# Performance work log

Measured on AMD Instinct MI355X. Metric: run time of the kernel, lower is better.

The kernel has to match this reference:

```python
"""Hybrid bidirectional encoder trunk (4 layers) applied to two request groups with shared weights.

Even layers: one combined input projection feeds (A) LongNet-style dilated sliding-window attention
(mixture of (window, dilation) = (128,1),(512,4),(2048,16), outputs mixed by softmax denominators,
partial rotary theta=5e5 on the first quarter of each head) and (B) grouped-query attention with
per-head RMS-normalised q/k and 2-D axial rotary over a GRID_W-wide token grid; the two outputs are
concatenated, multiplied by a SiLU gate path and sent through one output projection.
Odd layers: multi-scale centred mean pooling (windows 2,4,8,16 on four channel groups, minus the token),
per-group linear map, per-channel scale, SiLU gate, output projection.
Every layer: adaLN shift/scale from c before the mixer, sandwich RMSNorm, adaLN gate on the residual add.

Inputs:  x_prompt (BATCH, SEQ, D_MODEL), x_sample (DEC_BATCH, DEC_SEQ, D_MODEL),
         c_prompt (BATCH, D_MODEL), c_sample (DEC_BATCH, D_MODEL), weights.
Outputs: (y_prompt (BATCH, SEQ, D_MODEL), y_sample (DEC_BATCH, DEC_SEQ, D_MODEL)).
"""
import math
import jax, jax.numpy as jnp
from jax import lax

D_MODEL = 1024
BATCH = 16
SEQ = 4096
DEPTH = 4
DEC_BATCH = 4
DEC_SEQ = 4096

HEAD_DIM = 64
A_HEADS = 8
B_HEADS = 8
B_KV_HEADS = 2
A_WIDTH = A_HEADS * HEAD_DIM
B_WIDTH = B_HEADS * HEAD_DIM
B_KV_WIDTH = B_KV_HEADS * HEAD_DIM
MIX_WIDTH = A_WIDTH + B_WIDTH
ATTN_IN = 3 * A_WIDTH + B_WIDTH + 2 * B_KV_WIDTH + MIX_WIDTH
DILATED_PATTERNS = ((128, 1), (512, 4), (2048, 16))
ROPE_THETA = 500000.0
ROPE_DIM = HEAD_DIM // 4
AXIAL_THETA = 10000.0
GRID_W = 64
Q_BLOCK = 128
POOL_WINDOWS = (2, 4, 8, 16)
POOL_GROUPS = 4
POOL_WIDTH = D_MODEL
POOL_GROUP_DIM = POOL_WIDTH // POOL_GROUPS
NORM_EPS = 1e-6
NEG_INF = -1e30


def _rmsnorm(x, g):
    x32 = x.astype(jnp.float32)
    y = x32 * lax.rsqrt(jnp.mean(x32 * x32, axis=-1, keepdims=True) + NORM_EPS)
    return (y * g.astype(jnp.float32)).astype(x.dtype)


def _rope(x, pos, theta):
    r = x.shape[-1]
    inv = theta ** (-jnp.arange(0, r, 2, dtype=jnp.float32) / r)
    ang = pos.astype(jnp.float32)[:, None] * inv[None, :]
    cos = jnp.cos(ang)[:, None, :]
    sin = jnp.sin(ang)[:, None, :]
    x32 = x.astype(jnp.float32)
    x1, x2 = x32[..., : r // 2], x32[..., r // 2:]
    return jnp.concatenate([x1 * cos - x2 * sin, x1 * sin + x2 * cos], axis=-1).astype(x.dtype)


def _partial_rope(x, pos):
    return jnp.concatenate([_rope(x[..., :ROPE_DIM], pos, ROPE_THETA), x[..., ROPE_DIM:]], axis=-1)


def _axial_rope(x, row, col):
    half = HEAD_DIM // 2
    return jnp.concatenate([_rope(x[..., :half], row, AXIAL_THETA),
                            _rope(x[..., half:], col, AXIAL_THETA)], axis=-1)


def _banded_attention(q, k, v, radius):
    """Sliding-window attention |i-j| <= radius over (n, L, h, dh); returns normalised output and lse."""
    n, L, h, dh = q.shape
    blk = radius
    nb = -(-L // blk)
    lp = nb * blk
    qp = jnp.pad(q, ((0, 0), (0, lp - L), (0, 0), (0, 0))).reshape(n, nb, blk, h, dh)
    pad_k = ((0, 0), (blk, lp - L + blk), (0, 0), (0, 0))
    kb = jnp.pad(k, pad_k).reshape(n, nb + 2, blk, h, dh)
    vb = jnp.pad(v, pad_k).reshape(n, nb + 2, blk, h, dh)
    kw = jnp.concatenate([kb[:, :-2], kb[:, 1:-1], kb[:, 2:]], axis=2)
    vw = jnp.concatenate([vb[:, :-2], vb[:, 1:-1], vb[:, 2:]], axis=2)
    qpos = jnp.arange(lp).reshape(nb, blk)
    kpos = jnp.arange(nb)[:, None] * blk - blk + jnp.arange(3 * blk)[None, :]
    kp = kpos[:, None, :]
    valid = (jnp.abs(qpos[:, :, None] - kp) <= radius) & (kp >= 0) & (kp < L)
    s = jnp.einsum('nbqhd,nbkhd->nbhqk', qp, kw).astype(jnp.float32) / math.sqrt(dh)
    s = jnp.where(valid[None, :, None], s, NEG_INF)
    lse = jax.nn.logsumexp(s, axis=-1)
    p = jnp.exp(s - lse[..., None])
    o = jnp.einsum('nbhqk,nbkhd->nbqhd', p.astype(v.dtype), vw)
    o = o.reshape(n, lp, h, dh)[:, :L]
    lse = lse.transpose(0, 1, 3, 2).reshape(n, lp, h)[:, :L]
    return o, lse


def _dilated_window_attention(q, k, v):
    """LongNet mixture of dilations; keys gathered by stride via residue classes t mod d."""
    b, s, h, dh = q.shape
    outs, lses = [], []
    for window, dil in DILATED_PATTERNS:
        radius = window // (2 * dil)
        L = s // dil

        def to_res(t):
            return t.reshape(b, L, dil, h, dh).swapaxes(1, 2).reshape(b * dil, L, h, dh)

        o, lse = _banded_attention(to_res(q), to_res(k), to_res(v), radius)
        outs.append(o.reshape(b, dil, L, h, dh).swapaxes(1, 2).reshape(b, s, h, dh))
        lses.append(lse.reshape(b, dil, L, h).swapaxes(1, 2).reshape(b, s, h))
    wts = jax.nn.softmax(jnp.stack(lses), axis=0)
    out = jnp.einsum('pbsh,pbshd->bshd', wts, jnp.stack(outs).astype(jnp.float32))
    return out.astype(q.dtype)


def _blocked_gqa(q, k, v):
    """Bidirectional dense GQA swept in Q_BLOCK-query blocks. q (b,s,hq,dh), k/v (b,s,hkv,dh)."""
    b, s, hq, dh = q.shape
    hkv = k.shape[2]
    g = hq // hkv
    nb = s // Q_BLOCK
    qb = q.reshape(b, nb, Q_BLOCK, hkv, g, dh).transpose(1, 0, 2, 3, 4, 5)

    def one_block(qi):
        sc = jnp.einsum('bqhgd,bshd->bhgqs', qi, k).astype(jnp.float32) / math.sqrt(dh)
        p = jax.nn.softmax(sc, axis=-1)
        return jnp.einsum('bhgqs,bshd->bqhgd', p.astype(v.dtype), v)

    o = lax.map(one_block, qb)
    return o.transpose(1, 0, 2, 3, 4, 5).reshape(b, s, hq, dh)


def _attn_mixer(h, w_in, q_norm, k_norm, w_out):
    b, s, _ = h.shape
    proj = h @ w_in
    cuts = [A_WIDTH, 2 * A_WIDTH, 3 * A_WIDTH, 3 * A_WIDTH + B_WIDTH,
            3 * A_WIDTH + B_WIDTH + B_KV_WIDTH, 3 * A_WIDTH + B_WIDTH + 2 * B_KV_WIDTH]
    qa, ka, va, qb, kb, vb, gate = jnp.split(proj, cuts, axis=-1)
    pos = jnp.arange(s)
    qa = _partial_rope(qa.reshape(b, s, A_HEADS, HEAD_DIM), pos)
    ka = _partial_rope(ka.reshape(b, s, A_HEADS, HEAD_DIM), pos)
    va = va.reshape(b, s, A_HEADS, HEAD_DIM)
    oa = _dilated_window_attention(qa, ka, va).reshape(b, s, A_WIDTH)
    rows = s // GRID_W
    row = jnp.repeat(jnp.arange(rows), GRID_W)
    col = jnp.tile(jnp.arange(GRID_W), rows)
    qb = _axial_rope(_rmsnorm(qb.reshape(b, s, B_HEADS, HEAD_DIM), q_norm), row, col)
    kb = _axial_rope(_rmsnorm(kb.reshape(b, s, B_KV_HEADS, HEAD_DIM), k_norm), row, col)
    vb = vb.reshape(b, s, B_KV_HEADS, HEAD_DIM)
    ob = _blocked_gqa(qb, kb, vb).reshape(b, s, B_WIDTH)
    y = jnp.concatenate([oa, ob], axis=-1) * jax.nn.silu(gate)
    return y @ w_out


def _pool_mixer(h, w_in, w_grp, scale, w_out):
    b, s, _ = h.shape
    u, gate = jnp.split(h @ w_in, 2, axis=-1)
    u32 = u.astype(jnp.float32)
    cs = jnp.concatenate([jnp.zeros((b, 1, POOL_WIDTH), jnp.float32), jnp.cumsum(u32, axis=1)], axis=1)
    cs = cs.reshape(b, s + 1, POOL_GROUPS, POOL_GROUP_DIM)
    half = jnp.array(POOL_WINDOWS, dtype=jnp.int32) // 2
    t = jnp.arange(s, dtype=jnp.int32)[:, None]
    lo = jnp.clip(t - half[None, :], 0, s)
    hi = jnp.clip(t + half[None, :], 0, s)
    gidx = jnp.arange(POOL_GROUPS)[None, :]
    win_sum = cs[:, hi, gidx] - cs[:, lo, gidx]
    cnt = (hi - lo).astype(jnp.float32)[None, :, :, None]
    pooled = win_sum / cnt - u32.reshape(b, s, POOL_GROUPS, POOL_GROUP_DIM)
    mixed = jnp.einsum('bsgc,gcd->bsgd', pooled.astype(h.dtype), w_grp)
    mixed = mixed * scale.reshape(POOL_GROUPS, POOL_GROUP_DIM)
    y = mixed.reshape(b, s, POOL_WIDTH) * jax.nn.silu(gate)
    return y @ w_out


def _trunk(x, c, ada_w, ada_b, pre_norm, post_norm, attn_w_in, attn_q_norm, attn_k_norm,
           attn_w_out, pool_w_in, pool_w_grp, pool_scale, pool_w_out):
    for l in range(DEPTH):
        i = l // 2
        mod = jax.nn.silu(c) @ ada_w[l] + ada_b[l]
        shift, scl, gate = jnp.split(mod[:, None, :], 3, axis=-1)
        h = _rmsnorm(x, pre_norm[l]) * (1.0 + scl) + shift
        if l % 2 == 0:
            m = _attn_mixer(h, attn_w_in[i], attn_q_norm[i], attn_k_norm[i], attn_w_out[i])
        else:
            m = _pool_mixer(h, pool_w_in[i], pool_w_grp[i], pool_scale[i], pool_w_out[i])
        x = x + gate * _rmsnorm(m, post_norm[l])
    return x


def setup_inputs(seed: int = 0) -> dict:
    key = jax.random.key(seed)
    ks = jax.random.split(key, 20)
    n_attn = (DEPTH + 1) // 2
    n_pool = DEPTH // 2
    f32 = jnp.float32
    nrm = lambda k, shp: jax.random.normal(k, shp, f32)
    return {
        'x_prompt': nrm(ks[0], (BATCH, SEQ, D_MODEL)),
        'x_sample': nrm(ks[1], (DEC_BATCH, DEC_SEQ, D_MODEL)),
        'c_prompt': nrm(ks[2], (BATCH, D_MODEL)),
        'c_sample': nrm(ks[3], (DEC_BATCH, D_MODEL)),
        'ada_w': nrm(ks[4], (DEPTH, D_MODEL, 3 * D_MODEL)) * (0.3 * D_MODEL ** -0.5),
        'ada_b': nrm(ks[5], (DEPTH, 3 * D_MODEL)) * 0.01,
        'pre_norm': 1.0 + 0.05 * nrm(ks[6], (DEPTH, D_MODEL)),
        'post_norm': 1.0 + 0.05 * nrm(ks[7], (DEPTH, D_MODEL)),
        'attn_w_in': nrm(ks[8], (n_attn, D_MODEL, ATTN_IN)) * D_MODEL ** -0.5,
        'attn_q_norm': 1.0 + 0.05 * nrm(ks[9], (n_attn, HEAD_DIM)),
        'attn_k_norm': 1.0 + 0.05 * nrm(ks[10], (n_attn, HEAD_DIM)),
        'attn_w_out': nrm(ks[11], (n_attn, MIX_WIDTH, D_MODEL)) * MIX_WIDTH ** -0.5,
        'pool_w_in': nrm(ks[12], (n_pool, D_MODEL, 2 * POOL_WIDTH)) * D_MODEL ** -0.5,
        'pool_w_grp': nrm(ks[13], (n_pool, POOL_GROUPS, POOL_GROUP_DIM, POOL_GROUP_DIM)) * POOL_GROUP_DIM ** -0.5,
        'pool_scale': 1.0 + 0.1 * nrm(ks[14], (n_pool, POOL_WIDTH)),
        'pool_w_out': nrm(ks[15], (n_pool, POOL_WIDTH, D_MODEL)) * POOL_WIDTH ** -0.5,
    }


def reference(x_prompt, x_sample, c_prompt, c_sample, ada_w, ada_b, pre_norm, post_norm,
              attn_w_in, attn_q_norm, attn_k_norm, attn_w_out,
              pool_w_in, pool_w_grp, pool_scale, pool_w_out):
    y_prompt = _trunk(x_prompt, c_prompt, ada_w, ada_b, pre_norm, post_norm, attn_w_in, attn_q_norm,
                      attn_k_norm, attn_w_out, pool_w_in, pool_w_grp, pool_scale, pool_w_out)
    y_sample = _trunk(x_sample, c_sample, ada_w, ada_b, pre_norm, post_norm, attn_w_in, attn_q_norm,
                      attn_k_norm, attn_w_out, pool_w_in, pool_w_grp, pool_scale, pool_w_out)
    return (y_prompt, y_sample)
```

## Files before the change

kernel.hip:

```cpp
#ifndef PROBE_DUP
#define PROBE_DUP 0
#endif
#include <hip/hip_cooperative_groups.h>
#include <cmath>
#include <hip/hip_runtime.h>
#include <cstdio>
#include <cstdint>
#define GPTR(T, x) ((T*)(__attribute__((address_space(1))) T*)(x))
struct Args { const float* in[16]; float* out; unsigned char* ws; double invA[8]; double invX[16]; };
typedef const __attribute__((address_space(4))) Args* ArgsP;
__device__ __forceinline__ ArgsP argp() { ArgsP p = (ArgsP)__builtin_amdgcn_kernarg_segment_ptr(); asm volatile("" : "+s"(p)); return p; }
__device__ __forceinline__ const char* uni_ptr(const char* p) { const unsigned long long v = (unsigned long long)p; const unsigned lo = __builtin_amdgcn_readfirstlane((unsigned)v), hi = __builtin_amdgcn_readfirstlane((unsigned)(v >> 32)); return (const char*)(((unsigned long long)hi << 32) | lo); }
namespace pg8 {
#define PG8_LAS __attribute__((address_space(3)))
typedef unsigned short bf16_t;
typedef short bf16x8 __attribute__((ext_vector_type(8)));
typedef float f32x4 __attribute__((ext_vector_type(4)));
typedef unsigned u32x4 __attribute__((ext_vector_type(4)));
constexpr int BM = 256, BK = 64, HALF = 128, HTB = HALF * BK * 2  , STAGE_BYTES = 8 * HTB, NXCD = 8, WGM = 8;

__host__ __device__ __forceinline__ int lds_byte(int r, int c) { const int st = (r >> 4) * 2 + (c >> 5), rr = r & 15, cc = c & 31, ob = rr * 64 + cc * 2; return st * 1024 + (ob ^ (((ob >> 9) & 1) << 5)); }
__host__ __device__ __forceinline__ void stage_rc(int b, int& R, int& C) { const int st = b / 1024, sb = b % 1024, swz = sb ^ (((sb >> 9) & 1) << 5); R = (st >> 1) * 16 + swz / 64; C = (st & 1) * 32 + (swz % 64) / 2; }
__host__ __device__ __forceinline__ int perm32(int rho) { const int n = rho >> 4, i = rho & 15; return 8 * (i >> 2) + 4 * n + (i & 3); }

// ... 620 lines not shown
#pragma unroll
  for (int r = 0; r < 16; ++r) { p[r] = __builtin_amdgcn_exp2f(p[r]); sA += p[r]; }
  lrun += sA;
  u32x4 pwA, pwB;
#define WPK(P, B) attn_body::cvtpk_s(P[B], P[B + 1])
  pwA = (u32x4){WPK(p, 0), WPK(p, 2), WPK(p, 4), WPK(p, 6)}; pwB = (u32x4){WPK(p, 8), WPK(p, 10), WPK(p, 12), WPK(p, 14)};
#undef WPK
  __builtin_amdgcn_sched_barrier(0);
#pragma unroll
  for (int d0 = 0; d0 < 2; ++d0) { s16x4 lo0, hi0, lo1, hi1;
    asm volatile("ds_read_b64_tr_b16 %0,%1 offset:%c2" : "=&v"(lo0) : "v"(vb), "i"(d0 * 4096 + (2 * HS) * 1024) : "memory");
    asm volatile("ds_read_b64_tr_b16 %0,%1 offset:%c2" : "=&v"(hi0) : "v"(vb), "i"(d0 * 4096 + (2 * HS) * 1024 + 512) : "memory");
    asm volatile("ds_read_b64_tr_b16 %0,%1 offset:%c2" : "=&v"(lo1) : "v"(vb), "i"(d0 * 4096 + (2 * HS + 1) * 1024) : "memory");
    asm volatile("ds_read_b64_tr_b16 %0,%1 offset:%c2" : "=&v"(hi1) : "v"(vb), "i"(d0 * 4096 + (2 * HS + 1) * 1024 + 512) : "memory");
    asm volatile("s_waitcnt lgkmcnt(0)" ::: "memory"); __builtin_amdgcn_sched_barrier(0);
    o[d0] = __builtin_amdgcn_mfma_f32_32x32x16_bf16(__builtin_bit_cast(bf16x8, pwA), (bf16x8){lo0[0], lo0[1], lo0[2], lo0[3], hi0[0], hi0[1], hi0[2], hi0[3]}, o[d0], 0, 0, 0);
    o[d0] = __builtin_amdgcn_mfma_f32_32x32x16_bf16(__builtin_bit_cast(bf16x8, pwB), (bf16x8){lo1[0], lo1[1], lo1[2], lo1[3], hi1[0], hi1[1], hi1[2], hi1[3]}, o[d0], 0, 0, 0);
  }
}
__device__ __forceinline__ void win_unit(int b, int h, int ld, int c, int I0, const bf16* QA, const bf16* KA, const bf16* VA, bf16* OA, float* LSE, lptr Lb, volatile __attribute__((address_space(3))) float* wsf, int lane, int wid) {
  const int r32 = lane & 31, hi = lane >> 5; const int L = 4096 >> ld; const long rowbase = (long)b * 4096;
  const bf16* Kc = KA + (rowbase + c) * 512 + h * 64; const bf16* Vc = VA + (rowbase + c) * 512 + h * 64;
  const unsigned lbase = (unsigned)(uintptr_t)Lb;
  for (int dupl_ = 0; dupl_ < ((PROBE_DUP & 4096) ? 2 : 1); ++dupl_) {
  if (dupl_) { WIN_WAITV0(); __syncthreads(); }
#pragma unroll
  for (int kt = 0; kt < 6; ++kt) { const int key = clampi(I0 - 64 + 64 * kt + lane, 0, L - 1);
    attn_body::glds16(Kc + ((long)key << ld) * 512 + wid * 8, (unsigned)__builtin_amdgcn_readfirstlane(lbase + kt * 8192 + wid * 1024)); }
#pragma unroll
  for (int kt = 0; kt < 6; ++kt) { const int key = clampi(I0 - 64 + 64 * kt + 16 * (wid & 3) + (lane >> 2), 0, L - 1);
    attn_body::glds16(Vc + ((long)key << ld) * 512 + (wid >> 2) * 32 + (lane & 3) * 8, (unsigned)__builtin_amdgcn_readfirstlane(lbase + 49152 + kt * 8192 + wid * 1024)); }
  }
  const int i0 = I0 + 32 * wid, qi = i0 + r32;
  const bf16* Qrow = QA + (rowbase + ((long)qi << ld) + c) * 512 + h * 64 + hi * 8;
  bf16x8 qr[4];
#pragma unroll
  for (int d0 = 0; d0 < 4; ++d0) qr[d0] = *reinterpret_cast<const bf16x8*>(Qrow + d0 * 16);
  f32x16 o[2]; o[0] = f32x16{}; o[1] = f32x16{}; float mrun = -1e30f, lrun = 0.f;
  const int vb0 = (int)lbase + 49152 + ((lane >> 4) & 1) * 32 + (lane & 3) * 8 + (4 * hi + ((lane & 15) >> 2)) * 64;
  WIN_WAITV0(); __syncthreads();
  const int tb = wid >> 1;
  f32x16 negm = f32x16{};
#define WIN_KF(kt_) bf16x8 kf[8]; { const lptr kp = Lb + (kt_) * 8192 + hi * 1024 + r32 * 16; _Pragma("unroll") for (int j = 0; j < 4; ++j) { kf[2 * j] = *(const __attribute__((address_space(3))) bf16x8*)(kp + j * 2048); kf[2 * j + 1] = *(const __attribute__((address_space(3))) bf16x8*)(kp + j * 2048 + 512); } }
  { const int kt = tb + 1; WIN_KF(kt) tile_step2<0>(kf, qr, o, negm, mrun, lrun, I0 - 64 + 64 * kt, qi, L, hi, r32, vb0 + kt * 8192, wsf); }
  if ((wid & 1) == 0) {
    { const int kt = tb;     WIN_KF(kt) tile_step2<1>(kf, qr, o, negm, mrun, lrun, I0 - 64 + 64 * kt, qi, L, hi, r32, vb0 + kt * 8192, wsf); }
    { const int kt = tb + 2; WIN_KF(kt) tile_half<0>(kf, qr, o, negm, mrun, lrun, I0 - 64 + 64 * kt, qi, L, hi, r32, vb0 + kt * 8192, wsf); }
  } else {
    { const int kt = tb;     WIN_KF(kt) tile_half<1>(kf, qr, o, negm, mrun, lrun, I0 - 64 + 64 * kt, qi, L, hi, r32, vb0 + kt * 8192, wsf); }
    { const int kt = tb + 2; WIN_KF(kt) tile_step2<2>(kf, qr, o, negm, mrun, lrun, I0 - 64 + 64 * kt, qi, L, hi, r32, vb0 + kt * 8192, wsf); }
  }
#undef WIN_KF
  { auto rr = __builtin_amdgcn_permlane32_swap(__float_as_uint(lrun), __float_as_uint(lrun), false, false); lrun = __uint_as_float(rr[0]) + __uint_as_float(rr[1]); }
  const long tok = rowbase + ((long)qi << ld) + c;
  if (hi == 0) { wsf[32 + r32] = lrun; LSE[tok * 8 + h] = mrun + __builtin_amdgcn_logf(lrun); }
  WIN_WAITL0();
  __attribute__((address_space(3))) unsigned short* stg = (__attribute__((address_space(3))) unsigned short*)(Lb + 98304 + wid * 4096);
#pragma unroll
  for (int r = 0; r < 16; ++r) { const int orow = attn_body::crow(r, hi); const float rl = __builtin_amdgcn_rcpf(wsf[32 + orow]);
#pragma unroll
    for (int d0 = 0; d0 < 2; ++d0) stg[orow * 64 + d0 * 32 + r32] = (unsigned short)(attn_body::cvtpk_s(o[d0][r] * rl, 0.f) & 0xffffu); }
  WIN_WAITL0();
#pragma unroll
  for (int i = 0; i < 4; ++i) { const int row = i * 8 + (lane >> 3), ch = lane & 7; const u32x4 v = *(const __attribute__((address_space(3))) u32x4*)(stg + row * 64 + ch * 8);
    *(u32x4*)(OA + (rowbase + ((long)(i0 + row) << ld) + c) * 512 + h * 64 + ch * 8) = v; }
  WIN_WAITL0(); __syncthreads();
}
struct WU { int b, h, ld, c, I0, p; };
__device__ __forceinline__ WU win_decode(int it) { WU w; const int blk = it & 15, rest = it >> 4; w.p = rest % 3; w.h = (rest / 3) & 7; w.b = rest / 24; w.ld = 2 * w.p; const int u = blk * 256; w.c = u >> (12 - w.ld); w.I0 = u & ((4096 >> w.ld) - 1); return w; }
__device__ __forceinline__ void win_issue(const WU& w, const bf16* QA, const bf16* KA, const bf16* VA, unsigned lbase, int lane, int wid, bf16x8* qr) {
  const int r32 = lane & 31, hi = lane >> 5; const int L = 4096 >> w.ld; const long rowbase = (long)w.b * 4096;
  const bf16* Kc = KA + (rowbase + w.c) * 512 + w.h * 64; const bf16* Vc = VA + (rowbase + w.c) * 512 + w.h * 64;
#pragma unroll
  for (int kt = 0; kt < 6; ++kt) { const int key = clampi(w.I0 - 64 + 64 * kt + lane, 0, L - 1);
    attn_body::glds16(Kc + ((long)key << w.ld) * 512 + wid * 8, (unsigned)__builtin_amdgcn_readfirstlane(lbase + kt * 8192 + wid * 1024)); }
#pragma unroll
  for (int kt = 0; kt < 6; ++kt) { const int key = clampi(w.I0 - 64 + 64 * kt + 16 * (wid & 3) + (lane >> 2), 0, L - 1);
    attn_body::glds16(Vc + ((long)key << w.ld) * 512 + (wid >> 2) * 32 + (lane & 3) * 8, (unsigned)__builtin_amdgcn_readfirstlane(lbase + 49152 + kt * 8192 + wid * 1024)); }
  const int qi = w.I0 + 32 * wid + r32;
  const bf16* Qrow = QA + (rowbase + ((long)qi << w.ld) + w.c) * 512 + w.h * 64 + hi * 8;
#pragma unroll
  for (int d0 = 0; d0 < 4; ++d0) qr[d0] = *reinterpret_cast<const bf16x8*>(Qrow + d0 * 16);
}
__device__ __forceinline__ void win_phase(int vcu, int G, int bx, const bf16* QA, const bf16* KA, const bf16* VA, bf16* OAb, float* LSEb, lptr Lb, volatile __attribute__((address_space(3))) float* wsf, int lane, int wid) {
  constexpr int NUN = 81920 / 256 * 8 * 3;
  const int r32 = lane & 31, hi = lane >> 5; const unsigned lbase = (unsigned)(uintptr_t)Lb;
  const bool g256 = (G == 256);
#define WIN_IT(i_) (g256 ? (((vcu >> 5) * 20 + 2 * ((i_) / 3)) * 48 + (vcu & 31) * 3 + ((i_) % 3)) : (bx + (i_) * G))
  int it = WIN_IT(0); if (it >= NUN) return;
  WU cur = win_decode(it); bf16x8 qr[4]; win_issue(cur, QA, KA, VA, lbase, lane, wid, qr);
  const int vb0 = (int)lbase + 49152 + ((lane >> 4) & 1) * 32 + (lane & 3) * 8 + (4 * hi + ((lane & 15) >> 2)) * 64;
  const int tb = wid >> 1;
  for (int i = 0;; ++i) {
    const int itn = WIN_IT(i + 1); const bool has_next = g256 ? (i + 1 < 30) : (itn < NUN);
    const int ld = cur.ld, L = 4096 >> ld, I0 = cur.I0; const long rowbase = (long)cur.b * 4096; const int i0 = I0 + 32 * wid, qi = i0 + r32;
    asm volatile("s_waitcnt vmcnt(0) lgkmcnt(0)" ::: "memory"); __builtin_amdgcn_s_barrier(); asm volatile("" ::: "memory");
    f32x16 o[2]; o[0] = f32x16{}; o[1] = f32x16{}; float mrun = -1e30f, lrun = 0.f; f32x16 negm = f32x16{};
#define WIN_KF(kt_) bf16x8 kf[8]; { const lptr kp = Lb + (kt_) * 8192 + hi * 1024 + r32 * 16; _Pragma("unroll") for (int j = 0; j < 4; ++j) { kf[2 * j] = *(const __attribute__((address_space(3))) bf16x8*)(kp + j * 2048); kf[2 * j + 1] = *(const __attribute__((address_space(3))) bf16x8*)(kp + j * 2048 + 512); } }
    { const int kt = tb + 1; WIN_KF(kt) tile_step2<0>(kf, qr, o, negm, mrun, lrun, I0 - 64 + 64 * kt, qi, L, hi, r32, vb0 + kt * 8192, wsf); }
    if ((wid & 1) == 0) {
      { const int kt = tb;     WIN_KF(kt) tile_step2<1>(kf, qr, o, negm, mrun, lrun, I0 - 64 + 64 * kt, qi, L, hi, r32, vb0 + kt * 8192, wsf); }
      { const int kt = tb + 2; WIN_KF(kt) tile_half<0>(kf, qr, o, negm, mrun, lrun, I0 - 64 + 64 * kt, qi, L, hi, r32, vb0 + kt * 8192, wsf); }
    } else {
      { const int kt = tb;     WIN_KF(kt) tile_half<1>(kf, qr, o, negm, mrun, lrun, I0 - 64 + 64 * kt, qi, L, hi, r32, vb0 + kt * 8192, wsf); }
      { const int kt = tb + 2; WIN_KF(kt) tile_step2<2>(kf, qr, o, negm, mrun, lrun, I0 - 64 + 64 * kt, qi, L, hi, r32, vb0 + kt * 8192, wsf); }
    }
#undef WIN_KF
    asm volatile("s_waitcnt lgkmcnt(0)" ::: "memory"); __builtin_amdgcn_s_barrier(); asm volatile("" ::: "memory");
    WU nxt = cur;
    if (has_next) { nxt = win_decode(itn); win_issue(nxt, QA, KA, VA, lbase, lane, wid, qr); }
    bf16* OA = OAb + (size_t)cur.p * 81920 * 512; float* LSE = LSEb + (size_t)cur.p * 81920 * 8; const int h = cur.h, c = cur.c;
    { auto rr = __builtin_amdgcn_permlane32_swap(__float_as_uint(lrun), __float_as_uint(lrun), false, false); lrun = __uint_as_float(rr[0]) + __uint_as_float(rr[1]); }
    const long tok = rowbase + ((long)qi << ld) + c;
    if (hi == 0) { wsf[32 + r32] = lrun; LSE[tok * 8 + h] = mrun + __builtin_amdgcn_logf(lrun); }
    WIN_WAITL0();
    __attribute__((address_space(3))) unsigned short* stg = (__attribute__((address_space(3))) unsigned short*)(Lb + 98304 + wid * 4096);
#pragma unroll
    for (int r = 0; r < 16; ++r) { const int orow = attn_body::crow(r, hi); const float rl = __builtin_amdgcn_rcpf(wsf[32 + orow]);
#pragma unroll
      for (int d0 = 0; d0 < 2; ++d0) stg[orow * 64 + d0 * 32 + r32] = (unsigned short)(attn_body::cvtpk_s(o[d0][r] * rl, 0.f) & 0xffffu); }
    WIN_WAITL0();
#pragma unroll
    for (int q = 0; q < 4; ++q) { const int row = q * 8 + (lane >> 3), ch = lane & 7; const u32x4 v = *(const __attribute__((address_space(3))) u32x4*)(stg + row * 64 + ch * 8);
      *(u32x4*)(OA + (rowbase + ((long)(i0 + row) << ld) + c) * 512 + h * 64 + ch * 8) = v; }
    WIN_WAITL0();
    if (!has_next) break;
    cur = nxt; it = itn;
  }
}
}

namespace cg = cooperative_groups;
using pg8::NSEQ; using pg8::SEQL; using pg8::TOK; using pg8::DM_; using pg8::NPROMPT_TOK; using pg8::ATTN_IN_W; using pg8::MiB; using pg8::WS_MOD; using pg8::WS_TAB; using pg8::WS_W; using pg8::WS_LSE; using pg8::WS_H; using pg8::WS_SG; using pg8::WS_QA; using pg8::WS_KA; using pg8::WS_VA; using pg8::WS_QB; using pg8::WS_KB; using pg8::WS_VB; using pg8::WS_OA; using pg8::WS_END; using pg8::WO_AIN; using pg8::WO_AOUT; using pg8::WO_PIN; using pg8::WO_GRP; using pg8::WO_POUT;
#define LAS __attribute__((address_space(3)))
typedef unsigned short bf16u;
typedef float f32x4 __attribute__((ext_vector_type(4)));
typedef unsigned v4u __attribute__((ext_vector_type(4)));
typedef unsigned v2u __attribute__((ext_vector_type(2)));
#define XB_TMO      128
#define XB_XCNT(j)  (256  + 64 * (j))
#define XB_XSUB(j)  (1280 + 64 * (j))
#define XB_XGEN(j)  (2304 + 64 * (j))
#define XB_TOP      3328
#define XB_TOPGEN   3392
#define XCD_BAR_WORDS 3456
#define XB_SPIN_CAP (1u << 18)

__device__ __forceinline__ unsigned xb_ld(unsigned* p)              { return __hip_atomic_load(p, __ATOMIC_RELAXED, __HIP_MEMORY_SCOPE_AGENT); }
__device__ __forceinline__ unsigned xb_add(unsigned* p, unsigned v) { return __hip_atomic_fetch_add(p, v, __ATOMIC_RELAXED, __HIP_MEMORY_SCOPE_AGENT); }
__device__ __forceinline__ unsigned xb_xcc_id() { return (unsigned)__builtin_amdgcn_s_getreg((3 << 11) | 20) & 0xFu; }
#define XB_SPIN(cond, bar) do { unsigned _sp = 0; while (cond) { __builtin_amdgcn_s_sleep(1); \
    if ((++_sp & 255u) == 0u) { if (xb_ld(&(bar)[XB_TMO])) break; if (_sp > XB_SPIN_CAP) { atomicAdd(&(bar)[XB_TMO], 1u); break; } } } } while (0)

struct XcdBarrier {
    unsigned* bar; unsigned x;
    volatile LAS unsigned* st;
};

__device__ __forceinline__ XcdBarrier xcd_barrier_post(unsigned* bar, volatile LAS unsigned* st) {
    XcdBarrier b; b.bar = bar; b.x = xb_xcc_id(); b.st = st;
    if (threadIdx.x == 0) (void)xb_add(&bar[XB_XCNT(b.x)], 1u);
    return b;
}
__device__ __forceinline__ void xcd_barrier_complete(unsigned* bar, unsigned x, unsigned& nloc, unsigned& nx) {
    const unsigned G = gridDim.x * gridDim.y * gridDim.z;
    unsigned sum, cnt, mine, sp = 0u;
    for (;;) {
        sum = 0u; cnt = 0u; mine = 0u;
#pragma unroll
        for (unsigned j = 0; j < 16; ++j) { const unsigned c = xb_ld(&bar[XB_XCNT(j)]); sum += c; cnt += (c > 0u) ? 1u : 0u; mine = (j == x) ? c : mine; }
        if (sum == G) break;
        __builtin_amdgcn_s_sleep(1);
        if ((++sp & 255u) == 0u) { if (xb_ld(&bar[XB_TMO])) break; if (sp > XB_SPIN_CAP) { atomicAdd(&bar[XB_TMO], 1u); break; } }
    }
    nloc = mine > 0u ? mine : 1u; nx = cnt > 0u ? cnt : 1u;
}

__device__ __forceinline__ void xcd_barrier(const XcdBarrier& b) {
    asm volatile("s_waitcnt vmcnt(0)" ::: "memory");
    __syncthreads();
    if (threadIdx.x == 0) {
        unsigned* bar = b.bar;
        __builtin_amdgcn_s_waitcnt(0);
        unsigned nloc = b.st[0], nx = b.st[1];
        if (nloc == 0u) { xcd_barrier_complete(bar, b.x, nloc, nx); b.st[0] = nloc; b.st[1] = nx; }
        const unsigned old = xb_add(&bar[XB_XSUB(b.x)], 1u);
        const unsigned gen = old / nloc;
        if (old + 1u == (gen + 1u) * nloc) {
            __builtin_amdgcn_fence(__ATOMIC_RELEASE, "agent");
            asm volatile("s_waitcnt vmcnt(0)" ::: "memory");
            const unsigned og = xb_add(&bar[XB_TOP], 1u);
// ... 53 lines not shown
  const int b = gw / wpb, j0 = gw - b * wpb;
  f32x4 gp[4], g1[4], sh[4];
  { const float* md = MOD + ((size_t)l * NSEQ + b) * 3072; const float* mn = MOD + ((size_t)(l + 1) * NSEQ + b) * 3072;
#pragma unroll
    for (int j = 0; j < 4; ++j) { const int c = 256 * j + 4 * lane; gp[j] = *(const f32x4*)(post_norm + l * 1024 + c) * *(const f32x4*)(md + 2048 + c);
      if (do_next) { g1[j] = *(const f32x4*)(pre_norm + (l + 1) * 1024 + c) * (*(const f32x4*)(mn + 1024 + c) + 1.f); sh[j] = *(const f32x4*)(mn + c); } else { g1[j] = (f32x4){0.f, 0.f, 0.f, 0.f}; sh[j] = g1[j]; } } }
#define POST_LOAD(XV, MW, R0) do { const int mA_ = b * SEQL + (R0), mB_ = ((R0) + wpb) < SEQL ? mA_ + wpb : mA_; \
    _Pragma("unroll") for (int r = 0; r < 2; ++r) { const int m = r ? mB_ : mA_; const float* xr = (l == 0) ? ((m < NPROMPT_TOK) ? x_p + (size_t)m * 1024 : x_s + (size_t)(m - NPROMPT_TOK) * 1024) : out + (size_t)m * 1024; \
      _Pragma("unroll") for (int j = 0; j < 4; ++j) { XV[r][j] = *(const f32x4*)(xr + 256 * j + 4 * lane); MW[r][j] = *(const v2u*)(Mo + (size_t)m * 1024 + 256 * j + 4 * lane); } } } while (0)
  f32x4 xv[2][4]; v2u mw[2][4];
  if (j0 < SEQL) POST_LOAD(xv, mw, j0);
  for (int r0 = j0; r0 < SEQL; r0 += 2 * wpb) {
    const bool ok1 = (r0 + wpb) < SEQL; const int mA = b * SEQL + r0, mB = ok1 ? mA + wpb : mA;
    f32x4 xn_[2][4]; v2u mn_[2][4]; const int rn = r0 + 2 * wpb; const bool more = rn < SEQL;
    if (more) POST_LOAD(xn_, mn_, rn);
#pragma unroll
    for (int r = 0; r < 2; ++r) { const int m = r ? mB : mA; f32x4 mv[4]; float ss = 0.f;
#pragma unroll
      for (int j = 0; j < 4; ++j) { const v2u w = mw[r][j]; mv[j] = (f32x4){bflo(w.x), bfhi(w.x), bflo(w.y), bfhi(w.y)}; ss += (mv[j].x * mv[j].x + mv[j].y * mv[j].y) + (mv[j].z * mv[j].z + mv[j].w * mv[j].w); }
      const float rinv = rsqrtf(wave_sum(ss) * (1.f / 1024.f) + 1e-6f);
      if (r == 0 || ok1) {
        float s2 = 0.f;
#pragma unroll
        for (int j = 0; j < 4; ++j) { const int c = 256 * j + 4 * lane; const f32x4 xn = xv[r][j] + gp[j] * (mv[j] * rinv); xv[r][j] = xn; *(f32x4*)(out + (size_t)m * 1024 + c) = xn;
          s2 += (xn.x * xn.x + xn.y * xn.y) + (xn.z * xn.z + xn.w * xn.w); }
        if (do_next) { const float r2 = rsqrtf(wave_sum(s2) * (1.f / 1024.f) + 1e-6f);
#pragma unroll
          for (int j = 0; j < 4; ++j) { const int c = 256 * j + 4 * lane; const f32x4 hval = xv[r][j] * r2 * g1[j] + sh[j]; v2u o; o.x = pk2(hval.x, hval.y); o.y = pk2(hval.z, hval.w); *(v2u*)(H + (size_t)m * 1024 + c) = o; } }
      }
    }
    if (more) {
#pragma unroll
      for (int r = 0; r < 2; ++r)
#pragma unroll
        for (int j = 0; j < 4; ++j) { xv[r][j] = xn_[r][j]; mw[r][j] = mn_[r][j]; } }
  }
#undef POST_LOAD
}
#define PH_VARS \
  ArgsP ap = argp(); unsigned char* ws = GPTR(unsigned char, ap->ws); float* out = GPTR(float, ap->out); (void)out; \
  const float *x_p = GPTR(const float, ap->in[0]), *x_s = GPTR(const float, ap->in[1]), *c_p = GPTR(const float, ap->in[2]), *c_s = GPTR(const float, ap->in[3]), *ada_w = GPTR(const float, ap->in[4]), *ada_b = GPTR(const float, ap->in[5]), *pre_norm = GPTR(const float, ap->in[6]), *post_norm = GPTR(const float, ap->in[7]), *attn_w_in = GPTR(const float, ap->in[8]), *attn_qn = GPTR(const float, ap->in[9]), *attn_kn = GPTR(const float, ap->in[10]), \
              *attn_w_out = GPTR(const float, ap->in[11]), *pool_w_in = GPTR(const float, ap->in[12]), *pool_w_grp = GPTR(const float, ap->in[13]), *pool_scale = GPTR(const float, ap->in[14]), *pool_w_out = GPTR(const float, ap->in[15]); \
  (void)x_p; (void)x_s; (void)c_p; (void)c_s; (void)ada_w; (void)ada_b; (void)pre_norm; (void)post_norm; (void)attn_w_in; (void)attn_qn; (void)attn_kn; (void)attn_w_out; (void)pool_w_in; (void)pool_w_grp; (void)pool_scale; (void)pool_w_out; \
  float* ropeA = (float*)(ws + WS_TAB); float* ropeX = ropeA + 4096 * 16; float* MOD = (float*)(ws + WS_MOD); (void)ropeX; (void)MOD; \
  bf16u* Wb = (bf16u*)(ws + WS_W); (void)Wb; \
  bf16u *H = (bf16u*)(ws + WS_H), *SG = (bf16u*)(ws + WS_SG), *QA = (bf16u*)(ws + WS_QA), *KA = (bf16u*)(ws + WS_KA), *VA = (bf16u*)(ws + WS_VA), *QB = (bf16u*)(ws + WS_QB), *KB = (bf16u*)(ws + WS_KB), *VB = (bf16u*)(ws + WS_VB), \
        *OA = (bf16u*)(ws + WS_OA); \
  bf16u *Y = H, *Mo = QA, *U = QA, *PO = VA; float* LSE = (float*)(ws + WS_LSE); \
  (void)H; (void)SG; (void)QA; (void)KA; (void)VA; (void)QB; (void)KB; (void)VB; (void)OA; (void)Y; (void)Mo; (void)U; (void)PO; (void)LSE;

__global__ void __launch_bounds__(512, 2) fwd_mega(Args a) {
  extern __shared__ __attribute__((aligned(16))) unsigned char lds[];
  cg::grid_group grid = cg::this_grid();
  const int tid = threadIdx.x, lane = tid & 63, wave = __builtin_amdgcn_readfirstlane(tid >> 6);
  const int G = gridDim.x, bx = blockIdx.x; const int vcu = (G % 8 == 0) ? (bx % 8) * (G / 8) + bx / 8 : bx;
  const int gw = vcu * 8 + wave, NGW = G * 8;
  LAS unsigned char* L = (LAS unsigned char*)lds;
  if (tid < 2) ((volatile LAS unsigned*)(L + BARLDS_OFF))[tid] = 0u;
  __syncthreads();
  { ArgsP ap0 = argp(); (void)xcd_barrier_post((unsigned*)(GPTR(unsigned char, ap0->ws) + WS_BAR), (volatile LAS unsigned*)(L + BARLDS_OFF)); }
#define GRID_BAR() do { ArgsP apb = argp(); XcdBarrier xb_; xb_.bar = (unsigned*)(GPTR(unsigned char, apb->ws) + WS_BAR); xb_.x = xb_xcc_id(); xb_.st = (volatile LAS unsigned*)(L + BARLDS_OFF); xcd_barrier(xb_); } while (0)

  {
    PH_VARS
    LAS float* scr = (LAS float*)(L + wave * 16384);
    constexpr int I_AIN = 16 * 104, I_AOUT = 16 * 32, I_PIN = 16 * 64, I_GRP = 4 * 8, I_POUT = 16 * 32;
    constexpr int NIT = 2 * I_AIN + 2 * I_AOUT + 2 * I_PIN + 8 * I_GRP + 2 * I_POUT;
    for (int dup_ = 0; dup_ < ((PROBE_DUP & 1024) ? 2 : 1); ++dup_)
    for (int it = gw; it < NIT; it += NGW) {
      int r = it;
      if (r < 2 * I_AIN) { const int i = r / I_AIN; transpose_item(attn_w_in + (size_t)i * 1024 * 3328, 1024, 3328, Wb + WO_AIN + (size_t)i * 3328 * 1024, 0, scr, r % I_AIN, lane, true); continue; } r -= 2 * I_AIN;
      if (r < 2 * I_AOUT) { const int i = r / I_AOUT; transpose_item(attn_w_out + (size_t)i * 1024 * 1024, 1024, 1024, Wb + WO_AOUT + (size_t)i * 1024 * 1024, 0, scr, r % I_AOUT, lane, false); continue; } r -= 2 * I_AOUT;
      if (r < 2 * I_PIN) { const int i = r / I_PIN; transpose_item(pool_w_in + (size_t)i * 1024 * 2048, 1024, 2048, Wb + WO_PIN + (size_t)i * 2048 * 1024, 0, scr, r % I_PIN, lane, false); continue; } r -= 2 * I_PIN;
      if (r < 8 * I_GRP) { const int ig = r / I_GRP; transpose_item(pool_w_grp + (size_t)ig * 65536, 256, 256, Wb + WO_GRP + (size_t)(ig >> 2) * 262144, (ig & 3) * 256, scr, r % I_GRP, lane, false); continue; } r -= 8 * I_GRP;
      { const int i = r / I_POUT; transpose_item(pool_w_out + (size_t)i * 1024 * 1024, 1024, 1024, Wb + WO_POUT + (size_t)i * 1024 * 1024, 0, scr, r % I_POUT, lane, false); }
    }
    for (int e = bx * 512 + tid; e < 4096 * 8 + 64 * 16; e += G * 512) {
      int pos, j; double inv; float* dstc; float* dsts;
      if (e < 4096 * 8) { pos = e >> 3; j = e & 7; inv = ap->invA[j]; dstc = ropeA + pos * 16 + j; dsts = dstc + 8; }
      else { const int f = e - 4096 * 8; pos = f >> 4; j = f & 15; inv = ap->invX[j]; dstc = ropeX + pos * 32 + j; dsts = dstc + 16; }
      const double rev = (double)pos * inv * 0.15915494309189535; const float fr = (float)(rev - __builtin_rint(rev));
      *dstc = __builtin_amdgcn_cosf(fr); *dsts = __builtin_amdgcn_sinf(fr);
    }
    { LAS float* sc = (LAS float*)(L + wave * 16384); const int kc = wave;
#pragma unroll
      for (int b = 0; b < NSEQ; ++b)
#pragma unroll
        for (int q = 0; q < 2; ++q) { const int kk = kc * 128 + q * 64 + lane; const float cv = (b < 16) ? c_p[b * 1024 + kk] : c_s[(b - 16) * 1024 + kk]; sc[b * 128 + q * 64 + lane] = pg8::silu_f(cv); }
      asm volatile("s_waitcnt lgkmcnt(0)" ::: "memory");
      for (int it = gw; it < 4 * 48 * 8; it += NGW) {
        const int nbk = (it >> 3) % 48, l = it / 384; const int n = nbk * 64 + lane;
        float acc[NSEQ];
#pragma unroll
        for (int b = 0; b < NSEQ; ++b) acc[b] = 0.f;
        const float* wp = ada_w + ((size_t)l * 1024 + kc * 128) * 3072 + n;
#pragma unroll 16
        for (int k = 0; k < 128; ++k) { const float w = wp[(size_t)k * 3072];
#pragma unroll
          for (int b = 0; b < NSEQ; ++b) acc[b] += sc[b * 128 + k] * w; }
        const float bias = (kc == 0) ? ada_b[l * 3072 + n] : 0.f;
#pragma unroll
        for (int b = 0; b < NSEQ; ++b) atomicAdd(MOD + ((size_t)l * NSEQ + b) * 3072 + n, acc[b] + bias);
      }
    }
  }
  grid.sync();
  if (PROBE_DUP & 2048) { for (int q = 0; q < 20; ++q) GRID_BAR(); }
  for (int dup_ = 0; dup_ < ((PROBE_DUP & 512) ? 2 : 1); ++dup_) { PH_VARS
  for (int m0 = gw; m0 < TOK; m0 += 2 * NGW) {
    const bool ok1 = (m0 + NGW) < TOK; f32x4 v[2][4];
#pragma unroll
    for (int r = 0; r < 2; ++r) { const int m = (r && ok1) ? m0 + NGW : m0; const float* xr = (m < NPROMPT_TOK) ? x_p + (size_t)m * 1024 : x_s + (size_t)(m - NPROMPT_TOK) * 1024;
#pragma unroll
      for (int j = 0; j < 4; ++j) v[r][j] = *(const f32x4*)(xr + 256 * j + 4 * lane); }
#pragma unroll
    for (int r = 0; r < 2; ++r) { const int m = (r && ok1) ? m0 + NGW : m0; if (r == 0 || ok1) prenorm_store(v[r], pre_norm, MOD + (size_t)(m >> 12) * 3072, H + (size_t)m * 1024, lane); }
  } }
  GRID_BAR();

  for (int li = 0; li < 2; ++li) {
    {
      const int l = 2 * li;
      for (int dup_ = 0; dup_ < ((PROBE_DUP & 8) ? 2 : 1); ++dup_) { PH_VARS pg8::EpiP EP{li}; pg8::Gemm g{H, Wb + WO_AIN + (size_t)li * 3328 * 1024, TOK, ATTN_IN_W, 1024, 1024, 0}; pg8::StaticOrder S; S.init(TOK, ATTN_IN_W, G, bx);

#ifndef NO_G0
pg8::Epi<0> E{EP}; pg8::gemm_phase<pg8::Epi<0>, pg8::StaticOrder, true, true>(L, g, S, E);
#endif
 }
      GRID_BAR();
      for (int dup_ = 0; dup_ < ((PROBE_DUP & 1) ? 2 : 1); ++dup_) { PH_VARS const int nun = NSEQ * 8 * 16;
        { attn_body::bf16x8 qio[4]; bool pre = false;
        for (int i = 0;; ++i) {
          int b, h, qb, nb = 0, nh = 0, nqb = 0; bool has_next;
          if (G == 256) { if (i >= 10) break; const int xc = vcu >> 5, j = vcu & 31, pair = xc * 5 + (i >> 1), uip = (i & 1) * 32 + j; b = pair >> 1; h = (pair & 1) * 4 + (uip >> 4); qb = uip & 15;
            has_next = (i + 1 < 10); { const int i2 = i + 1, pair2 = xc * 5 + (i2 >> 1), uip2 = (i2 & 1) * 32 + j; nb = pair2 >> 1; nh = (pair2 & 1) * 4 + (uip2 >> 4); nqb = uip2 & 15; } }
          else { const int n = i * G + bx; if (n >= nun) break; b = n >> 7; h = (n >> 4) & 7; qb = n & 15; const int n2 = n + G; has_next = n2 < nun; nb = n2 >> 7; nh = (n2 >> 4) & 7; nqb = n2 & 15; }
#ifndef NO_DENSE
          attn_body::attn_unit<8>(b, h, qb, (const attn_body::bf16*)QB, (const attn_body::bf16*)KB, (const attn_body::bf16*)VB, (attn_body::bf16*)Y, (const attn_body::bf16*)SG, (char*)lds, pre, qio, has_next, nb, nh, nqb);
#endif
          pre = has_next;
        } }
      }
      __syncthreads();
      for (int dup_ = 0; dup_ < ((PROBE_DUP & 2) ? 2 : 1); ++dup_) { PH_VARS const int lane = opq(tid) & 63; win::lptr wl = (win::lptr)(L + wave * 16384); volatile LAS float* wsf = (volatile LAS float*)(L + WSF_OFF + wave * 256);
        win::win_phase(vcu, G, bx, (const win::bf16*)QA, (const win::bf16*)KA, (const win::bf16*)VA, (win::bf16*)OA, LSE, (win::lptr)L, wsf, lane, wave);
      }
      GRID_BAR();
      for (int dup_ = 0; dup_ < ((PROBE_DUP & 4) ? 2 : 1); ++dup_) { PH_VARS
      for (int m0 = gw; m0 < TOK; m0 += 2 * NGW) {
        const int lane = opq(tid) & 63; const int hh = lane >> 3; const bool ok1 = (m0 + NGW) < TOK;
        float ls[2][3]; v4u ov[2][3]; v4u gv[2];
#pragma unroll
        for (int r = 0; r < 2; ++r) { const int m = (r && ok1) ? m0 + NGW : m0;
#pragma unroll
          for (int p = 0; p < 3; ++p) { ls[r][p] = LSE[((size_t)p * TOK + m) * 8 + hh]; ov[r][p] = *(const v4u*)(OA + ((size_t)p * TOK + m) * 512 + 8 * lane); }
          gv[r] = *(const v4u*)(SG + (size_t)m * 1024 + 8 * lane); }
#pragma unroll
        for (int r = 0; r < 2; ++r) { const int m = (r && ok1) ? m0 + NGW : m0;
          const float mx = fmaxf(fmaxf(ls[r][0], ls[r][1]), ls[r][2]); float wsum = 0.f;
#pragma unroll
          for (int p = 0; p < 3; ++p) { ls[r][p] = __builtin_amdgcn_exp2f(ls[r][p] - mx); wsum += ls[r][p]; }
          const float rw = 1.f / wsum; float accv[8];
#pragma unroll
          for (int j = 0; j < 8; ++j) accv[j] = 0.f;
#pragma unroll
          for (int p = 0; p < 3; ++p) { const float wgt = ls[r][p] * rw;
#pragma unroll
            for (int q = 0; q < 4; ++q) { accv[2 * q] += wgt * bflo(ov[r][p][q]); accv[2 * q + 1] += wgt * bfhi(ov[r][p][q]); } }
          v4u o;
#pragma unroll
          for (int q = 0; q < 4; ++q) o[q] = pk2(accv[2 * q] * bflo(gv[r][q]), accv[2 * q + 1] * bfhi(gv[r][q]));
          if (r == 0 || ok1) *(v4u*)(Y + (size_t)m * 1024 + 8 * lane) = o;
        }
      } }
      GRID_BAR();
      for (int dup_ = 0; dup_ < ((PROBE_DUP & 32) ? 2 : 1); ++dup_) { PH_VARS pg8::EpiP EP{li}; pg8::Gemm g{Y, Wb + WO_AOUT + (size_t)li * 1024 * 1024, TOK, 1024, 1024, 1024, 0}; pg8::StaticOrder S; S.init(TOK, 1024, G, bx);

#ifndef NO_G3
pg8::Epi<3> E{EP}; pg8::gemm_phase<pg8::Epi<3>, pg8::StaticOrder, true, true>(L, g, S, E);
#endif
 }
      GRID_BAR();
      { PH_VARS
      { const int lane = opq(tid) & 63; post_phase(l, true, x_p, x_s, out, Mo, MOD, post_norm, pre_norm, H, gw, NGW, lane); } }
      GRID_BAR();
    }
    {
      const int l = 2 * li + 1;
      for (int dup_ = 0; dup_ < ((PROBE_DUP & 16) ? 2 : 1); ++dup_) { PH_VARS pg8::EpiP EP{li}; pg8::Gemm g{H, Wb + WO_PIN + (size_t)li * 2048 * 1024, TOK, 2048, 1024, 1024, 0}; pg8::StaticOrder S; S.init(TOK, 2048, G, bx);

#ifndef NO_G1
pg8::Epi<1> E{EP}; pg8::gemm_phase<pg8::Epi<1>, pg8::StaticOrder, true, true>(L, g, S, E);
#endif
 }
      GRID_BAR();
      for (int dup_ = 0; dup_ < ((PROBE_DUP & 256) ? 2 : 1); ++dup_) { PH_VARS
      for (int it = gw; it < TOK / 16 * 4; it += NGW) {
        const int lane = opq(tid) & 63; const int gidx = it & 3, m0 = (it >> 2) * 16 + 8 * (lane >> 5), t0 = m0 & 4095, ch = gidx * 32 + (lane & 31);
        const bf16u* base = U + (size_t)(m0 - t0) * 1024 + 8 * ch; bf16u* dstp = PO + (size_t)m0 * 1024 + 8 * ch;
#define POOL_BODY(HALF) { v4u w[8 + 2 * HALF]; \
          _Pragma("unroll") for (int d = 0; d < 8 + 2 * HALF; ++d) { int tt = t0 - HALF + d; tt = tt < 0 ? 0 : (tt > 4095 ? 4095 : tt); w[d] = *(const v4u*)(base + (size_t)tt * 1024); } \
          float s[8]; _Pragma("unroll") for (int j = 0; j < 8; ++j) s[j] = 0.f; \
          _Pragma("unroll") for (int d = 0; d < 2 * HALF; ++d) { const int tt = t0 - HALF + d; const float f = (tt >= 0 && tt < 4096) ? 1.f : 0.f; \
            _Pragma("unroll") for (int j = 0; j < 4; ++j) { s[2 * j] += f * bflo(w[d][j]); s[2 * j + 1] += f * bfhi(w[d][j]); } } \
          _Pragma("unroll") for (int i = 0; i < 8; ++i) { const int t = t0 + i; const int lo = (t - HALF) < 0 ? 0 : t - HALF, hi2 = (t + HALF) > 4096 ? 4096 : t + HALF; const float rc = 1.f / (float)(hi2 - lo); \
            const v4u uw = w[i + HALF]; v4u o; \
            _Pragma("unroll") for (int j = 0; j < 4; ++j) o[j] = pk2(s[2 * j] * rc - bflo(uw[j]), s[2 * j + 1] * rc - bfhi(uw[j])); \
            *(v4u*)(dstp + (size_t)i * 1024) = o; \
            if (i < 7) { const int ta = t + HALF + 0, tb = t - HALF; const float fa = (ta < 4096) ? 1.f : 0.f, fb = (tb >= 0) ? 1.f : 0.f; \
              _Pragma("unroll") for (int j = 0; j < 4; ++j) { s[2 * j] += fa * bflo(w[i + 2 * HALF][j]) - fb * bflo(w[i][j]); s[2 * j + 1] += fa * bfhi(w[i + 2 * HALF][j]) - fb * bfhi(w[i][j]); } } } }
        if (gidx == 0) POOL_BODY(1) else if (gidx == 1) POOL_BODY(2) else if (gidx == 2) POOL_BODY(4) else POOL_BODY(8)
#undef POOL_BODY
      } }
      GRID_BAR();
      for (int dup_ = 0; dup_ < ((PROBE_DUP & 64) ? 2 : 1); ++dup_) { PH_VARS pg8::EpiP EP{li}; pg8::Gemm g{PO, Wb + WO_GRP + (size_t)li * 262144, TOK, 1024, 256, 1024, 512}; pg8::StaticOrder S; S.init(TOK, 1024, G, bx);

#ifndef NO_G2
pg8::Epi<2> E{EP}; pg8::gemm_phase<pg8::Epi<2>, pg8::StaticOrder, true, true>(L, g, S, E);
#endif
 }
      GRID_BAR();
      for (int dup_ = 0; dup_ < ((PROBE_DUP & 32) ? 2 : 1); ++dup_) { PH_VARS pg8::EpiP EP{li}; pg8::Gemm g{Y, Wb + WO_POUT + (size_t)li * 1024 * 1024, TOK, 1024, 1024, 1024, 0}; pg8::StaticOrder S; S.init(TOK, 1024, G, bx);

#ifndef NO_G3
pg8::Epi<3> E{EP}; pg8::gemm_phase<pg8::Epi<3>, pg8::StaticOrder, true, true>(L, g, S, E);
#endif
 }
      GRID_BAR();
// ... 30 lines not shown
```

Before: 6.154 ms.

## Use per-XCD atomic work queue for windowed attention units and restructure adaLN GEMV

In the dilated-window attention phase with 256 blocks, the fixed 30-unit static assignment per block is replaced by a dynamic queue: each XCD gets its own atomic counter over its 960 units, and each block fetches the next unit index during the current unit's compute and passes it through LDS. This is meant to balance load when units finish at different rates, at the cost of an atomic per unit and a dependence on the counters being zeroed per layer. Separately, the adaLN modulation GEMV now stages all silu(c) values in shared LDS once per block and lets each wave iterate over all k-chunks, instead of fixing the k-chunk to the wave index.

```diff
diff --git a/kernel.hip b/kernel.hip
--- a/kernel.hip
+++ b/kernel.hip
@@ -726,19 +726,25 @@
 #pragma unroll
   for (int d0 = 0; d0 < 4; ++d0) qr[d0] = *reinterpret_cast<const bf16x8*>(Qrow + d0 * 16);
 }
-__device__ __forceinline__ void win_phase(int vcu, int G, int bx, const bf16* QA, const bf16* KA, const bf16* VA, bf16* OAb, float* LSEb, lptr Lb, volatile __attribute__((address_space(3))) float* wsf, int lane, int wid) {
+__device__ __forceinline__ void win_phase(int vcu, int G, int bx, const bf16* QA, const bf16* KA, const bf16* VA, bf16* OAb, float* LSEb, lptr Lb, volatile __attribute__((address_space(3))) float* wsf, int lane, int wid, unsigned* qctr) {
   constexpr int NUN = 81920 / 256 * 8 * 3;
   const int r32 = lane & 31, hi = lane >> 5; const unsigned lbase = (unsigned)(uintptr_t)Lb;
   const bool g256 = (G == 256);
 #define WIN_IT(i_) (g256 ? (((vcu >> 5) * 20 + 2 * ((i_) / 3)) * 48 + (vcu & 31) * 3 + ((i_) % 3)) : (bx + (i_) * G))
-  int it = WIN_IT(0); if (it >= NUN) return;
+  volatile __attribute__((address_space(3))) int* qslot = (volatile __attribute__((address_space(3))) int*)(Lb + 131072 + 64);
+  const int qbase = (vcu >> 5) * 960; unsigned* myq = qctr + (vcu >> 5) * 64;
+  int it;
+  if (g256) { if (wid == 0 && lane == 0) qslot[0] = (int)__hip_atomic_fetch_add(myq, 1u, __ATOMIC_RELAXED, __HIP_MEMORY_SCOPE_AGENT);
+    __syncthreads(); const int q0_ = __builtin_amdgcn_readfirstlane(qslot[0]); if (q0_ >= 960) return; it = qbase + q0_; }
+  else { it = WIN_IT(0); if (it >= NUN) return; }
   WU cur = win_decode(it); bf16x8 qr[4]; win_issue(cur, QA, KA, VA, lbase, lane, wid, qr);
   const int vb0 = (int)lbase + 49152 + ((lane >> 4) & 1) * 32 + (lane & 3) * 8 + (4 * hi + ((lane & 15) >> 2)) * 64;
   const int tb = wid >> 1;
   for (int i = 0;; ++i) {
-    const int itn = WIN_IT(i + 1); const bool has_next = g256 ? (i + 1 < 30) : (itn < NUN);
+    int itn = g256 ? 0 : WIN_IT(i + 1); bool has_next = g256 ? false : (itn < NUN);
     const int ld = cur.ld, L = 4096 >> ld, I0 = cur.I0; const long rowbase = (long)cur.b * 4096; const int i0 = I0 + 32 * wid, qi = i0 + r32;
     asm volatile("s_waitcnt vmcnt(0) lgkmcnt(0)" ::: "memory"); __builtin_amdgcn_s_barrier(); asm volatile("" ::: "memory");
+    int tick_ = 0; if (g256 && wid == 0 && lane == 0) tick_ = (int)__hip_atomic_fetch_add(myq, 1u, __ATOMIC_RELAXED, __HIP_MEMORY_SCOPE_AGENT);
     f32x16 o[2]; o[0] = f32x16{}; o[1] = f32x16{}; float mrun = -1e30f, lrun = 0.f; f32x16 negm = f32x16{};
 #define WIN_KF(kt_) bf16x8 kf[8]; { const lptr kp = Lb + (kt_) * 8192 + hi * 1024 + r32 * 16; _Pragma("unroll") for (int j = 0; j < 4; ++j) { kf[2 * j] = *(const __attribute__((address_space(3))) bf16x8*)(kp + j * 2048); kf[2 * j + 1] = *(const __attribute__((address_space(3))) bf16x8*)(kp + j * 2048 + 512); } }
     { const int kt = tb + 1; WIN_KF(kt) tile_step2<0>(kf, qr, o, negm, mrun, lrun, I0 - 64 + 64 * kt, qi, L, hi, r32, vb0 + kt * 8192, wsf); }
@@ -750,7 +756,9 @@
       { const int kt = tb + 2; WIN_KF(kt) tile_step2<2>(kf, qr, o, negm, mrun, lrun, I0 - 64 + 64 * kt, qi, L, hi, r32, vb0 + kt * 8192, wsf); }
     }
 #undef WIN_KF
+    if (g256 && wid == 0 && lane == 0) qslot[(i + 1) & 1] = tick_;
     asm volatile("s_waitcnt lgkmcnt(0)" ::: "memory"); __builtin_amdgcn_s_barrier(); asm volatile("" ::: "memory");
+    if (g256) { const int qn_ = __builtin_amdgcn_readfirstlane(qslot[(i + 1) & 1]); has_next = qn_ < 960; itn = qbase + qn_; }
     WU nxt = cur;
     if (has_next) { nxt = win_decode(itn); win_issue(nxt, QA, KA, VA, lbase, lane, wid, qr); }
     bf16* OA = OAb + (size_t)cur.p * 81920 * 512; float* LSE = LSEb + (size_t)cur.p * 81920 * 8; const int h = cur.h, c = cur.c;
@@ -970,22 +978,20 @@
       const double rev = (double)pos * inv * 0.15915494309189535; const float fr = (float)(rev - __builtin_rint(rev));
       *dstc = __builtin_amdgcn_cosf(fr); *dsts = __builtin_amdgcn_sinf(fr);
     }
-    { LAS float* sc = (LAS float*)(L + wave * 16384); const int kc = wave;
-#pragma unroll
-      for (int b = 0; b < NSEQ; ++b)
-#pragma unroll
-        for (int q = 0; q < 2; ++q) { const int kk = kc * 128 + q * 64 + lane; const float cv = (b < 16) ? c_p[b * 1024 + kk] : c_s[(b - 16) * 1024 + kk]; sc[b * 128 + q * 64 + lane] = pg8::silu_f(cv); }
-      asm volatile("s_waitcnt lgkmcnt(0)" ::: "memory");
+    __syncthreads();
+    { LAS float* sc = (LAS float*)L;
+      for (int e = tid; e < NSEQ * 1024; e += 512) { const int b = e >> 10, kk = e & 1023; const float cv = (b < 16) ? c_p[b * 1024 + kk] : c_s[(b - 16) * 1024 + kk]; sc[e] = pg8::silu_f(cv); }
+      __syncthreads();
       for (int it = gw; it < 4 * 48 * 8; it += NGW) {
-        const int nbk = (it >> 3) % 48, l = it / 384; const int n = nbk * 64 + lane;
+        const int kc = it & 7, nbk = (it >> 3) % 48, l = it / 384; const int n = nbk * 64 + lane;
         float acc[NSEQ];
 #pragma unroll
         for (int b = 0; b < NSEQ; ++b) acc[b] = 0.f;
         const float* wp = ada_w + ((size_t)l * 1024 + kc * 128) * 3072 + n;
 #pragma unroll 16
-        for (int k = 0; k < 128; ++k) { const float w = wp[(size_t)k * 3072];
-#pragma unroll
-          for (int b = 0; b < NSEQ; ++b) acc[b] += sc[b * 128 + k] * w; }
+        for (int k = 0; k < 128; ++k) { const float w = wp[(size_t)k * 3072]; const int kk = kc * 128 + k;
+#pragma unroll
+          for (int b = 0; b < NSEQ; ++b) acc[b] += sc[b * 1024 + kk] * w; }
         const float bias = (kc == 0) ? ada_b[l * 3072 + n] : 0.f;
 #pragma unroll
         for (int b = 0; b < NSEQ; ++b) atomicAdd(MOD + ((size_t)l * NSEQ + b) * 3072 + n, acc[b] + bias);
@@ -1031,7 +1037,7 @@
       }
       __syncthreads();
       for (int dup_ = 0; dup_ < ((PROBE_DUP & 2) ? 2 : 1); ++dup_) { PH_VARS const int lane = opq(tid) & 63; win::lptr wl = (win::lptr)(L + wave * 16384); volatile LAS float* wsf = (volatile LAS float*)(L + WSF_OFF + wave * 256);
-        win::win_phase(vcu, G, bx, (const win::bf16*)QA, (const win::bf16*)KA, (const win::bf16*)VA, (win::bf16*)OA, LSE, (win::lptr)L, wsf, lane, wave);
+        win::win_phase(vcu, G, bx, (const win::bf16*)QA, (const win::bf16*)KA, (const win::bf16*)VA, (win::bf16*)OA, LSE, (win::lptr)L, wsf, lane, wave, (unsigned*)(ws + WS_BAR + 16384) + li * 8 * 64);
       }
       GRID_BAR();
       for (int dup_ = 0; dup_ < ((PROBE_DUP & 4) ? 2 : 1); ++dup_) { PH_VARS
```

New measurement: 6.027 ms, median of 2. 2.1% less time.
